# Performance work log

Hardware: AMD Instinct MI355X
Metric: run time of the kernel (lower is better)

## Reference

```python
"""Two layers of a hybrid diffusion / flow-matching backbone over latent tokens with an un-noised context prefix.

Each layer: adaLN-modulated RMSNorm -> ONE combined input projection whose columns are partitioned into
three parallel head groups (differential attention | FNet Fourier mixing | Conformer convolution module) ->
concatenation over head groups -> ONE output projection -> gated residual; then adaLN-modulated RMSNorm ->
SwiGLU FFN -> gated residual. Context tokens use the same weights, are modulated by c_ctx, and read only
context tokens; latent queries attend in one softmax to all latent keys plus all context keys.

Inputs: x (BATCH, SEQ, D_MODEL), c (BATCH, D_MODEL), ctx (BATCH, CTX_LEN, D_MODEL), c_ctx (D_MODEL,),
plus per-layer parameters stacked along a leading DEPTH axis.
Output: latent stream (BATCH, SEQ, D_MODEL) after the final RMSNorm.
"""
import math
import jax
import jax.numpy as jnp
from jax import lax

D_MODEL = 1024
BATCH = 8
SEQ = 2048
DEPTH = 2

GRID_W = 64
CTX_LEN = 256

ATTN_QK_DIM = 64
ATTN_V_DIM = 2 * ATTN_QK_DIM
ATTN_WIDTH = D_MODEL // 2
ATTN_HEADS = ATTN_WIDTH // ATTN_V_DIM
QK_WIDTH = ATTN_HEADS * ATTN_QK_DIM
FOURIER_WIDTH = D_MODEL // 4
FOURIER_GROUPS = 4
FOURIER_GROUP_DIM = FOURIER_WIDTH // FOURIER_GROUPS
CONV_WIDTH = D_MODEL // 4
CONV_GROUPS = 4
CONV_GROUP_DIM = CONV_WIDTH // CONV_GROUPS
CONV_K = 31
MIX_WIDTH = ATTN_WIDTH + FOURIER_WIDTH + CONV_WIDTH
IN_WIDTH = 4 * QK_WIDTH + ATTN_WIDTH + FOURIER_WIDTH + 2 * CONV_WIDTH
D_FF = -(-8 * D_MODEL // (3 * 256)) * 256
Q_BLOCK = 128
ROPE_BASE = 10000.0
EPS = 1e-6


def rms_norm(x, g):
    xf = x.astype(jnp.float32)
    y = xf * lax.rsqrt(jnp.mean(xf * xf, axis=-1, keepdims=True) + EPS)
    return (y * g.astype(jnp.float32)).astype(x.dtype)


def axial_rope_tables(rows):
    row = jnp.repeat(jnp.arange(rows, dtype=jnp.float32), GRID_W)
    col = jnp.tile(jnp.arange(GRID_W, dtype=jnp.float32), rows)
    n_freq = ATTN_QK_DIM // 4
    inv_freq = ROPE_BASE ** (-jnp.arange(n_freq, dtype=jnp.float32) / n_freq)
    ang = jnp.concatenate([row[:, None] * inv_freq, col[:, None] * inv_freq], axis=-1)
    return jnp.cos(ang), jnp.sin(ang)


def apply_axial_rope(x, cos, sin):
    b, n, h, d = x.shape
    xr = x.reshape(b, n, h, 2, 2, d // 4)
    x1, x2 = xr[..., 0, :], xr[..., 1, :]
    cs = cos.reshape(1, n, 1, 2, d // 4).astype(x.dtype)
    sn = sin.reshape(1, n, 1, 2, d // 4).astype(x.dtype)
    out = jnp.stack([x1 * cs - x2 * sn, x2 * cs + x1 * sn], axis=-2)
    return out.reshape(b, n, h, d)


def diff_attention(q1, q2, k1, k2, v, lam):
    scale = ATTN_QK_DIM ** -0.5
    s1 = jnp.einsum('bhqd,bhkd->bhqk', q1, k1, preferred_element_type=jnp.float32) * scale
    s2 = jnp.einsum('bhqd,bhkd->bhqk', q2, k2, preferred_element_type=jnp.float32) * scale
    p = jax.nn.softmax(s1, axis=-1) - lam * jax.nn.softmax(s2, axis=-1)
    return jnp.einsum('bhqk,bhkv->bhqv', p.astype(v.dtype), v)


def blocked_diff_attention(q1, q2, k1, k2, v, lam):
    b, h, n, dk = q1.shape
    nblk = n // Q_BLOCK
    def to_blocks(q):
        return q.reshape(b, h, nblk, Q_BLOCK, dk).transpose(2, 0, 1, 3, 4)
    out = lax.map(lambda qs: diff_attention(qs[0], qs[1], k1, k2, v, lam), (to_blocks(q1), to_blocks(q2)))
    return out.transpose(1, 2, 0, 3, 4).reshape(b, h, n, ATTN_V_DIM)


def fourier_mix(u, w_f):
    b, n, _ = u.shape
    ug = u.astype(jnp.float32).reshape(b, n, FOURIER_GROUPS, FOURIER_GROUP_DIM)
    f = jnp.fft.fftn(ug, axes=(1, 3), norm='ortho').real.astype(u.dtype)
    y = jnp.einsum('bngc,gcd->bngd', f, w_f)
    return y.reshape(b, n, FOURIER_WIDTH)


def conformer_conv(u, conv_w, conv_b, ln_g, ln_b, w_pw2):
    b, n, _ = u.shape
    a, gate = jnp.split(u, 2, axis=-1)
    z = a * jax.nn.sigmoid(gate)
    z = lax.conv_general_dilated(z, conv_w[:, None, :].astype(z.dtype), window_strides=(1,),
                                 padding=[(CONV_K // 2, CONV_K // 2)],
                                 dimension_numbers=('NWC', 'WIO', 'NWC'),
                                 feature_group_count=CONV_WIDTH) + conv_b
    zf = z.astype(jnp.float32).reshape(b, n, CONV_GROUPS, CONV_GROUP_DIM)
    mu = jnp.mean(zf, axis=-1, keepdims=True)
    var = jnp.mean(jnp.square(zf - mu), axis=-1, keepdims=True)
    zn = ((zf - mu) * lax.rsqrt(var + EPS)).reshape(b, n, CONV_WIDTH)
    zn = zn * ln_g.astype(jnp.float32) + ln_b.astype(jnp.float32)
    return jax.nn.silu(zn).astype(u.dtype) @ w_pw2


def hybrid_mixer(h_lat, h_ctx, cos, sin, w_in, lq1, lk1, lq2, lk2, subln_g, w_fourier,
                 conv_w, conv_b, ln_g, ln_b, w_conv_out, w_out, layer_idx, need_ctx_out):
    lam_init = 0.8 - 0.6 * math.exp(-0.3 * layer_idx)
    lam = (jnp.exp(jnp.sum(lq1.astype(jnp.float32) * lk1.astype(jnp.float32)))
           - jnp.exp(jnp.sum(lq2.astype(jnp.float32) * lk2.astype(jnp.float32))) + lam_init)
    split_at = (QK_WIDTH, 2 * QK_WIDTH, 3 * QK_WIDTH, 4 * QK_WIDTH, 4 * QK_WIDTH + ATTN_WIDTH,
                4 * QK_WIDTH + ATTN_WIDTH + FOURIER_WIDTH)

    def project(h):
        return jnp.split(h @ w_in, split_at, axis=-1)

    def heads(t, dh):
        b, n, _ = t.shape
        return t.reshape(b, n, ATTN_HEADS, dh)

    def plain(t, dh):
        return heads(t, dh).transpose(0, 2, 1, 3)

    def rope(t):
        return apply_axial_rope(heads(t, ATTN_QK_DIM), cos, sin).transpose(0, 2, 1, 3)

    q1l, q2l, k1l, k2l, vl, ufl, ucl = project(h_lat)
    q1c, q2c, k1c, k2c, vc, ufc, ucc = project(h_ctx)
    k1_ctx, k2_ctx, v_ctx = plain(k1c, ATTN_QK_DIM), plain(k2c, ATTN_QK_DIM), plain(vc, ATTN_V_DIM)
    k1_all = jnp.concatenate([k1_ctx, rope(k1l)], axis=2)
    k2_all = jnp.concatenate([k2_ctx, rope(k2l)], axis=2)
    v_all = jnp.concatenate([v_ctx, plain(vl, ATTN_V_DIM)], axis=2)
    o_lat = blocked_diff_attention(rope(q1l), rope(q2l), k1_all, k2_all, v_all, lam)

    def finish(o_attn, uf, uc):
        o = rms_norm(o_attn, subln_g) * (1.0 - lam_init)
        b, h, n, dv = o.shape
        o = o.transpose(0, 2, 1, 3).reshape(b, n, h * dv)
        yf = fourier_mix(uf, w_fourier)
        yc = conformer_conv(uc, conv_w, conv_b, ln_g, ln_b, w_conv_out)
        return jnp.concatenate([o, yf, yc], axis=-1) @ w_out

    y_lat = finish(o_lat, ufl, ucl)
    y_ctx = None
    if need_ctx_out:
        o_ctx = diff_attention(plain(q1c, ATTN_QK_DIM), plain(q2c, ATTN_QK_DIM), k1_ctx, k2_ctx, v_ctx, lam)
        y_ctx = finish(o_ctx, ufc, ucc)
    return y_lat, y_ctx


def swiglu(h, w1, w3, w2):
    return (jax.nn.silu(h @ w1) * (h @ w3)) @ w2


def setup_inputs(seed: int = 0) -> dict:
    key = jax.random.key(seed)
    ks = jax.random.split(key, 25)
    f32 = jnp.float32
    D = D_MODEL

    def nrm(k, shape, s):
        return jax.random.normal(k, shape, f32) * s

    return {
        'x': nrm(ks[0], (BATCH, SEQ, D), 1.0),
        'c': nrm(ks[1], (BATCH, D), 1.0),
        'ctx': nrm(ks[2], (BATCH, CTX_LEN, D), 1.0),
        'c_ctx': nrm(ks[3], (D,), 1.0),
        'w_ada': nrm(ks[4], (DEPTH, D, 6 * D), 0.5 * D ** -0.5),
        'b_ada': nrm(ks[5], (DEPTH, 6 * D), 0.02),
        'norm1_g': 1.0 + nrm(ks[6], (DEPTH, D), 0.05),
        'norm2_g': 1.0 + nrm(ks[7], (DEPTH, D), 0.05),
        'w_in': nrm(ks[8], (DEPTH, D, IN_WIDTH), D ** -0.5),
        'lam_q1': nrm(ks[9], (DEPTH, ATTN_QK_DIM), 0.1),
        'lam_k1': nrm(ks[10], (DEPTH, ATTN_QK_DIM), 0.1),
        'lam_q2': nrm(ks[11], (DEPTH, ATTN_QK_DIM), 0.1),
        'lam_k2': nrm(ks[12], (DEPTH, ATTN_QK_DIM), 0.1),
        'subln_g': 1.0 + nrm(ks[13], (DEPTH, ATTN_V_DIM), 0.05),
        'w_fourier': nrm(ks[14], (DEPTH, FOURIER_GROUPS, FOURIER_GROUP_DIM, FOURIER_GROUP_DIM), FOURIER_GROUP_DIM ** -0.5),
        'conv_w': nrm(ks[15], (DEPTH, CONV_K, CONV_WIDTH), CONV_K ** -0.5),
        'conv_b': nrm(ks[16], (DEPTH, CONV_WIDTH), 0.02),
        'conv_ln_g': 1.0 + nrm(ks[17], (DEPTH, CONV_WIDTH), 0.05),
        'conv_ln_b': nrm(ks[18], (DEPTH, CONV_WIDTH), 0.02),
        'w_conv_out': nrm(ks[19], (DEPTH, CONV_WIDTH, CONV_WIDTH), CONV_WIDTH ** -0.5),
        'w_out': nrm(ks[20], (DEPTH, MIX_WIDTH, D), MIX_WIDTH ** -0.5),
        'w_ffn1': nrm(ks[21], (DEPTH, D, D_FF), D ** -0.5),
        'w_ffn3': nrm(ks[22], (DEPTH, D, D_FF), D ** -0.5),
        'w_ffn2': nrm(ks[23], (DEPTH, D_FF, D), D_FF ** -0.5),
        'final_g': 1.0 + nrm(ks[24], (D,), 0.05),
    }


def reference(x, c, ctx, c_ctx, w_ada, b_ada, norm1_g, norm2_g, w_in, lam_q1, lam_k1, lam_q2, lam_k2,
              subln_g, w_fourier, conv_w, conv_b, conv_ln_g, conv_ln_b, w_conv_out, w_out,
              w_ffn1, w_ffn3, w_ffn2, final_g):
    n_lat = x.shape[1]
    rows = n_lat // GRID_W
    cos, sin = axial_rope_tables(rows)
    for l in range(DEPTH):
        last = l == DEPTH - 1
        mod_lat = (jax.nn.silu(c) @ w_ada[l] + b_ada[l])[:, None, :]
        mod_ctx = (jax.nn.silu(c_ctx) @ w_ada[l] + b_ada[l])[None, None, :]
        sh1, sc1, g1, sh2, sc2, g2 = jnp.split(mod_lat, 6, axis=-1)
        csh1, csc1, cg1, csh2, csc2, cg2 = jnp.split(mod_ctx, 6, axis=-1)
        h_lat = rms_norm(x, norm1_g[l]) * (1.0 + sc1) + sh1
        h_ctx = rms_norm(ctx, norm1_g[l]) * (1.0 + csc1) + csh1
        y_lat, y_ctx = hybrid_mixer(h_lat, h_ctx, cos, sin, w_in[l], lam_q1[l], lam_k1[l], lam_q2[l], lam_k2[l],
                                    subln_g[l], w_fourier[l], conv_w[l], conv_b[l], conv_ln_g[l], conv_ln_b[l],
                                    w_conv_out[l], w_out[l], l, not last)
        x = x + g1 * y_lat
        h_lat = rms_norm(x, norm2_g[l]) * (1.0 + sc2) + sh2
        x = x + g2 * swiglu(h_lat, w_ffn1[l], w_ffn3[l], w_ffn2[l])
        if not last:
            ctx = ctx + cg1 * y_ctx
            h_ctx = rms_norm(ctx, norm2_g[l]) * (1.0 + csc2) + csh2
            ctx = ctx + cg2 * swiglu(h_ctx, w_ffn1[l], w_ffn3[l], w_ffn2[l])
    return rms_norm(x, final_g)
```

## Files before the change

kernel.hip:

```cpp
#include <hip/hip_runtime.h>
#include <hip/hip_cooperative_groups.h>
#include <cstdint>
#include <cstdio>
namespace cg = cooperative_groups;
#ifndef PROBE
#define PROBE 0
#endif

#define LAS __attribute__((address_space(3)))
typedef unsigned short bf16_t;
typedef short bf16x8 __attribute__((ext_vector_type(8)));
typedef float f32x4 __attribute__((ext_vector_type(4)));
typedef float f32x16 __attribute__((ext_vector_type(16)));
typedef unsigned u32x4 __attribute__((ext_vector_type(4)));
typedef unsigned u32x2 __attribute__((ext_vector_type(2)));

constexpr int NB = 8, SEQ = 2048, DM = 1024, CTXL = 256, NLAT = NB * SEQ, NCTX = NB * CTXL, MTOT = NLAT + NCTX;
constexpr int INW = 2560, INW_SRC = 2304, DFF = 2816, N13 = 2 * DFF, KCAT = CTXL + SEQ;
constexpr float EPSV = 1e-6f;
constexpr float QSCALE = 0.125f * 1.4426950408889634f;
constexpr int LDS_BYTES = 147456;
constexpr int XCD_BAR_WORDS_C = 3456;

constexpr size_t MiB = 1u << 20;
constexpr size_t WS_WIN = 0, WS_WOUT = 10 * MiB, WS_W13 = 14 * MiB, WS_W2 = 36 * MiB, WS_WSM = 47 * MiB, WS_DFTL = 48 * MiB, WS_DFTC = 64 * MiB;
constexpr size_t WS_MOD = 64 * MiB + 256 * 1024, WS_ROPE = 64 * MiB + 768 * 1024, WS_XCTX = 65 * MiB, WS_H = 73 * MiB, WS_R = 109 * MiB;
constexpr size_t WS_Q1 = WS_R, WS_Q2 = WS_R + 9 * MiB, WS_K1 = WS_R + 18 * MiB, WS_K2 = WS_R + 27 * MiB, WS_VT = WS_R + 36 * MiB, WS_TTL = WS_R + 54 * MiB,
                 WS_TTC = WS_R + 70 * MiB, WS_UC = WS_R + 72 * MiB, WS_MIX = WS_R + 90 * MiB, WS_ACT = WS_R, WS_END = WS_R + 131 * MiB;
constexpr size_t MOD_BYTES = 2 * 9 * 6144 * 4;
constexpr int WSM_L = 256 * 512 + 256 * 256;
constexpr size_t WS_BAR = 64 * MiB + 704 * 1024, WS_PCNT = WS_BAR + 14336, ZERO_BYTES = WS_PCNT + 2 * 64 * 256 - WS_MOD;

struct Params {
    const float *x, *c, *ctx, *c_ctx, *w_ada, *b_ada, *norm1_g, *norm2_g, *w_in, *lam_q1, *lam_k1, *lam_q2, *lam_k2, *subln_g, *w_fourier, *conv_w, *conv_b,
        *conv_ln_g, *conv_ln_b, *w_conv_out, *w_out, *w_ffn1, *w_ffn3, *w_ffn2, *final_g;
    float* out; unsigned char* ws;
};

__device__ __forceinline__ unsigned cvt_pk_bf16(float lo, float hi) { unsigned r; asm("v_cvt_pk_bf16_f32 %0, %1, %2" : "=v"(r) : "v"(lo), "v"(hi)); return r; }
__device__ __forceinline__ u32x2 pack4(f32x4 v) { u32x2 w; w.x = cvt_pk_bf16(v[0], v[1]); w.y = cvt_pk_bf16(v[2], v[3]); return w; }
__device__ __forceinline__ bf16_t f2bf(float v) { return (bf16_t)(cvt_pk_bf16(v, 0.f) & 0xffffu); }
__device__ __forceinline__ float wave_sum(float v) {
#pragma unroll
    for (int o = 1; o < 64; o <<= 1) v += __shfl_xor(v, o);
    return v;
}
__device__ __forceinline__ int fresh_tid() { int t = threadIdx.x; asm volatile("" : "+v"(t)); return t; }
__device__ __forceinline__ float max3f(float a, float b, float c) { float r; asm("v_max3_f32 %0, %1, %2, %3" : "=v"(r) : "v"(a), "v"(b), "v"(c)); return r; }
__device__ __forceinline__ float sigmoidf_(float v) { return __builtin_amdgcn_rcpf(1.f + __expf(-v)); }


#define XB_TMO      128
#define XB_XCNT(j)  (256  + 64 * (j))
#define XB_XSUB(j)  (1280 + 64 * (j))
// ... 142 lines not shown
    if (wr == 1) PG8_BAR;
    PG8_WAIT_V(2); PG8_BAR;
    PG8_STAGE(PG8_SB(1, 0), cB + kstep, voffB); PG8_STAGE(PG8_SA(1, 0), cA + kstep, voffA); PG8_STAGE(PG8_SB(1, 1), cB + hstepB + kstep, voffB);
    PG8_WAIT_V(6); PG8_BAR;
    for (;;) {
        const bool has_next = S.next(ui + 1, nxt);
        const char* nA = has_next ? (const char*)g.A + (size_t)nxt.pm * tstepA + (size_t)nxt.pn * g.a_pn_off * 2 + (size_t)nxt.k0 * 2 : cA; const char* nB = has_next ? (const char*)g.Bt + (size_t)nxt.pn * tstepB + (size_t)nxt.k0 * 2 : cB;
        const int ntc = cur.nt < 0 ? nt : cur.nt;
        for (int t = 0; t < ntc; t += 2) {
            const bool last = (t == ntc - 2);
            const char* a1 = cA + (size_t)(t + 1) * kstep;
            const char* a2 = last ? nA : cA + (size_t)(t + 2) * kstep; const char* b2 = last ? nB : cB + (size_t)(t + 2) * kstep;
            const char* a3 = a2 + kstep; const char* b3 = b2 + kstep;
            PG8_LDB(B0, 0, 0); PG8_LDB(B1, 0, 1); PG8_SCHED; PG8_LDA(At, 0, 0); PG8_STAGE(PG8_SA(1, 1), a1 + hstepA, voffA);
            PG8_WAIT_V(8); PG8_WAIT_L(0); PG8_BAR; PG8_MMA(0, 0, At, B0); PG8_MMA(0, 1, At, B1); PG8_BAR; PG8_SCHED;
            PG8_LDA(At, 0, 1); PG8_STAGE(PG8_SB(0, 0), b2, voffB); PG8_STAGE(PG8_SB(0, 1), b2 + hstepB, voffB); PG8_STAGE(PG8_SA(0, 0), a2, voffA);
            PG8_WAIT_V(8); PG8_WAIT_L(0); PG8_BAR; PG8_MMA(1, 0, At, B0); PG8_MMA(1, 1, At, B1); PG8_BAR; PG8_SCHED;
            PG8_LDB(B0, 1, 0); PG8_LDB(B1, 1, 1); PG8_SCHED; PG8_LDA(At, 1, 0); PG8_STAGE(PG8_SA(0, 1), a2 + hstepA, voffA);
            PG8_WAIT_V(8); PG8_WAIT_L(0); PG8_BAR; PG8_MMA(0, 0, At, B0); PG8_MMA(0, 1, At, B1); PG8_BAR; PG8_SCHED;
            PG8_LDA(At, 1, 1); PG8_STAGE(PG8_SB(1, 0), b3, voffB); PG8_STAGE(PG8_SB(1, 1), b3 + hstepB, voffB); PG8_STAGE(PG8_SA(1, 0), a3, voffA);
            PG8_WAIT_V(8); PG8_WAIT_L(0); PG8_BAR; PG8_MMA(1, 0, At, B0); PG8_MMA(1, 1, At, B1); PG8_BAR; PG8_SCHED;
        }
        if constexpr (ALIGN_EPI) { if (wr == 0) PG8_BAR; }
        if constexpr (!Epi::AFTER_DRAIN) E(acc, cur, wr, wc, fr, fq);
        if (!has_next) break;
#pragma unroll
        for (int a = 0; a < 2; ++a)
#pragma unroll
            for (int b = 0; b < 2; ++b)
#pragma unroll
                for (int m = 0; m < 4; ++m)
#pragma unroll
                    for (int n = 0; n < 2; ++n) acc[a][b][m][n] = (f32x4){0.f, 0.f, 0.f, 0.f};
        cur = nxt; cA = nA; cB = nB; ++ui;
        if constexpr (ALIGN_EPI) { if (wr == 1) PG8_BAR; }
    }
    PG8_WAIT_V(0);
    if constexpr (!ALIGN_EPI) { if (wr == 0) PG8_BAR; }
    PG8_BAR;
    if constexpr (Epi::AFTER_DRAIN) E.fused(acc, cur, wr, wc, fr, fq, lds, wid, lane);
#undef PG8_SA
#undef PG8_SB
#undef PG8_STAGE
#undef PG8_LDA
#undef PG8_LDB
#undef PG8_MMA
#undef PG8_WAIT_V
#undef PG8_WAIT_L
#undef PG8_BAR
#undef PG8_SCHED
}
}

typedef f32x4 Acc[2][2][4][2];

struct EpiInProj {
    static constexpr bool PERM = false;
    static constexpr bool AFTER_DRAIN = false;
    bf16_t *Q1, *Q2, *K1c, *K2c, *VT, *TTl, *TTc, *UC; const float* rope;
    __device__ __forceinline__ void operator()(const Acc& acc, const pg8::Unit& u, int wr, int wc, int fr, int fq) const {
        const int pn = u.pn; const bool lat = u.pm < 64;
#pragma unroll
        for (int ai = 0; ai < 2; ++ai)
#pragma unroll
            for (int m = 0; m < 4; ++m) {
                const int row = u.pm * 256 + ai * 128 + wr * 64 + m * 16 + fr;
                int b, t; if (lat) { b = row >> 11; t = row & 2047; } else { const int rc = row - NLAT; b = rc >> 8; t = rc & 255; }
                const int pos = lat ? CTXL + t : t;
                if (pn < 4) {
                    bf16_t* dst;
                    if (pn == 0) dst = Q1 + (size_t)row * 256; else if (pn == 1) dst = Q2 + (size_t)row * 256;
                    else if (pn == 2) dst = K1c + ((size_t)b * KCAT + pos) * 256; else dst = K2c + ((size_t)b * KCAT + pos) * 256;
                    const float scale = pn < 2 ? QSCALE : 1.f;
                    const int ax = fq >> 1, fh = fq & 1;
                    u32x4 w1, w2;
#pragma unroll
                    for (int bj = 0; bj < 2; ++bj) {
                        f32x4 cs = {1.f, 1.f, 1.f, 1.f}, sn = {0.f, 0.f, 0.f, 0.f};
                        if (lat) { const int pidx = ax ? (t & 63) : (t >> 6); cs = *(const f32x4*)(rope + pidx * 16 + 8 * fh + 4 * bj); sn = *(const f32x4*)(rope + 1024 + pidx * 16 + 8 * fh + 4 * bj); }
                        const f32x4 x1 = acc[ai][bj][m][0], x2 = acc[ai][bj][m][1];
                        const u32x2 p1 = pack4((x1 * cs - x2 * sn) * scale), p2 = pack4((x2 * cs + x1 * sn) * scale);
// ... 13 lines not shown
                } else if (pn < 8) {
                    const int s = pn - 6;
#pragma unroll
                    for (int bj = 0; bj < 2; ++bj)
#pragma unroll
                        for (int n = 0; n < 2; ++n) {
                            const int jf = bj * 128 + wc * 32 + n * 16 + 4 * fq;
                            const f32x4 v = acc[ai][bj][m][n];
                            if (lat) { bf16_t* dst = TTl + (((size_t)b * 256 + jf) * 2 + s) * SEQ + t; dst[0] = f2bf(v[0]); dst[2 * SEQ] = f2bf(v[1]); dst[4 * SEQ] = f2bf(v[2]); dst[6 * SEQ] = f2bf(v[3]); }
                            else { bf16_t* dst = TTc + (((size_t)b * 256 + jf) * 2 + s) * CTXL + t; dst[0] = f2bf(v[0]); dst[2 * CTXL] = f2bf(v[1]); dst[4 * CTXL] = f2bf(v[2]); dst[6 * CTXL] = f2bf(v[3]); }
                        }
                } else {
                    bf16_t* dst = UC + (size_t)row * 512 + (pn - 8) * 256 + wc * 32 + 8 * fq;
#pragma unroll
                    for (int n = 0; n < 2; ++n) { const u32x2 p0 = pack4(acc[ai][0][m][n]), p1 = pack4(acc[ai][1][m][n]); *(u32x4*)(dst + 128 * n) = (u32x4){p0.x, p0.y, p1.x, p1.y}; }
                }
            }
    }
};

struct EpiRes {
    static constexpr bool PERM = false;
    static constexpr bool AFTER_DRAIN = false;
    const float* xin_lat; const float* xin_ctx; float* xout_lat; float* xout_ctx; const float* mod; int goff; float* pb;
    __device__ __forceinline__ void operator()(const Acc& acc, const pg8::Unit& u, int wr, int wc, int fr, int fq) const {
        const int tile0 = u.pm * 256, colb = u.pn * 256 + wc * 32 + 4 * fq, rloc = wr * 64 + fr;
        if (u.flags & 1) {
            float* pq = pb + ((size_t)(u.flags >> 1) * NCTX + (tile0 - NLAT) + rloc) * DM + colb;
#pragma unroll
            for (int ai = 0; ai < 2; ++ai)
#pragma unroll
                for (int m = 0; m < 4; ++m)
#pragma unroll
                    for (int bj = 0; bj < 2; ++bj)
#pragma unroll
                        for (int n = 0; n < 2; ++n) *(f32x4*)(pq + (size_t)(ai * 128 + m * 16) * DM + bj * 128 + n * 16) = acc[ai][bj][m][n];
            return;
        }
        const bool lat = tile0 < NLAT;
        const float* xi = (lat ? xin_lat + (size_t)tile0 * DM : xin_ctx + (size_t)(tile0 - NLAT) * DM) + (size_t)rloc * DM + colb;
        float* xo = (lat ? xout_lat + (size_t)tile0 * DM : xout_ctx + (size_t)(tile0 - NLAT) * DM) + (size_t)rloc * DM + colb;
        const float* gp = mod + (lat ? (tile0 >> 11) : 8) * 6144 + goff + colb;
        f32x4 gt[2][2];
#pragma unroll
        for (int bj = 0; bj < 2; ++bj)
#pragma unroll
            for (int n = 0; n < 2; ++n) gt[bj][n] = *(const f32x4*)(gp + bj * 128 + n * 16);
        f32x4 xv[2][2][2];
#define ER_LOAD(buf, g_) do { const float* xp_ = xi + (size_t)(((g_) >> 2) * 128 + ((g_) & 3) * 16) * DM; \
            _Pragma("unroll") for (int bj = 0; bj < 2; ++bj) _Pragma("unroll") for (int n = 0; n < 2; ++n) xv[buf][bj][n] = *(const f32x4*)(xp_ + bj * 128 + n * 16); } while (0)
        ER_LOAD(0, 0);
#pragma unroll
        for (int g_ = 0; g_ < 8; ++g_) {
            if (g_ + 1 < 8) ER_LOAD((g_ + 1) & 1, g_ + 1);
            float* xq = xo + (size_t)((g_ >> 2) * 128 + (g_ & 3) * 16) * DM;
#pragma unroll
            for (int bj = 0; bj < 2; ++bj)
#pragma unroll
                for (int n = 0; n < 2; ++n) *(f32x4*)(xq + bj * 128 + n * 16) = xv[g_ & 1][bj][n] + gt[bj][n] * acc[g_ >> 2][bj][g_ & 3][n];
        }
#undef ER_LOAD
    }
};

template <int MODE>
struct EpiPanelNorm {
    static constexpr bool PERM = false;
    static constexpr bool AFTER_DRAIN = true;
    const float* xin; float* out; const float* mod; int goff; const float* final_g; unsigned* slots; unsigned* cnt; bf16_t* Hout; int sh_off, sc_off;
    __device__ __forceinline__ void fused(Acc& acc, const pg8::Unit& u, int wr, int wc, int fr, int fq, LAS unsigned char* lds, int wid, int lane) const {
        const int tile0 = u.pm * 256, colb = u.pn * 256 + wc * 32 + 4 * fq, rloc = wr * 64 + fr;
        const float* xi = xin + (size_t)(tile0 + rloc) * DM + colb;
        float* xo = out + (size_t)(tile0 + rloc) * DM + colb;
        const float* gp = mod + (tile0 >> 11) * 6144 + goff + colb;
        f32x4 gt[2][2];
#pragma unroll
        for (int bj = 0; bj < 2; ++bj)
#pragma unroll
            for (int n = 0; n < 2; ++n) gt[bj][n] = *(const f32x4*)(gp + bj * 128 + n * 16);
        f32x4 xv[2][2][2];
#define EF_LOAD(buf, g_) do { const float* xp_ = xi + (size_t)(((g_) >> 2) * 128 + ((g_) & 3) * 16) * DM; \
            _Pragma("unroll") for (int bj = 0; bj < 2; ++bj) _Pragma("unroll") for (int n = 0; n < 2; ++n) xv[buf][bj][n] = *(const f32x4*)(xp_ + bj * 128 + n * 16); } while (0)
        LAS float* P = (LAS float*)lds;
        LAS float* S = (LAS float*)(lds + 4096);
        EF_LOAD(0, 0);
#pragma unroll
        for (int g_ = 0; g_ < 8; ++g_) {
            if (g_ + 1 < 8) EF_LOAD((g_ + 1) & 1, g_ + 1);
            float sq = 0.f;
#pragma unroll
            for (int bj = 0; bj < 2; ++bj)
#pragma unroll
                for (int n = 0; n < 2; ++n) { const f32x4 xn = xv[g_ & 1][bj][n] + gt[bj][n] * acc[g_ >> 2][bj][g_ & 3][n]; acc[g_ >> 2][bj][g_ & 3][n] = xn;
                    if (MODE == 1) *(f32x4*)(xo + (size_t)((g_ >> 2) * 128 + (g_ & 3) * 16) * DM + bj * 128 + n * 16) = xn;
                    sq += (xn[0] * xn[0] + xn[1] * xn[1]) + (xn[2] * xn[2] + xn[3] * xn[3]); }
            sq += __shfl_xor(sq, 16); sq += __shfl_xor(sq, 32);
            if (fq == 0) P[((g_ >> 2) * 128 + wr * 64 + (g_ & 3) * 16 + fr) * 4 + wc] = sq;
        }
#undef EF_LOAD
        asm volatile("s_waitcnt lgkmcnt(0)" ::: "memory"); __builtin_amdgcn_s_barrier(); asm volatile("" ::: "memory");
        const int row = wid * 32 + (lane & 31);
        if (lane < 32) { const float tsum = (P[row * 4 + 0] + P[row * 4 + 1]) + (P[row * 4 + 2] + P[row * 4 + 3]);
            __hip_atomic_store(slots + (size_t)(tile0 + row) * 4 + u.pn, __float_as_uint(tsum), __ATOMIC_RELAXED, __HIP_MEMORY_SCOPE_AGENT); }
        asm volatile("s_waitcnt vmcnt(0)" ::: "memory");
        if (lane == 0) __hip_atomic_fetch_add(cnt + 64 * u.pm, 1u, __ATOMIC_RELAXED, __HIP_MEMORY_SCOPE_AGENT);
        if (wid == 0) {
            unsigned sp = 0;
            while ((unsigned)__builtin_amdgcn_readfirstlane(__hip_atomic_load(cnt + 64 * u.pm, __ATOMIC_RELAXED, __HIP_MEMORY_SCOPE_AGENT)) < 32u) { __builtin_amdgcn_s_sleep(2); if (++sp > (1u << 20)) break; }
            __builtin_amdgcn_fence(__ATOMIC_ACQUIRE, "agent");
        }
        asm volatile("s_waitcnt vmcnt(0) lgkmcnt(0)" ::: "memory"); __builtin_amdgcn_s_barrier(); asm volatile("" ::: "memory");
        if (lane < 32) { float tot = 0.f;
#pragma unroll
            for (int t4 = 0; t4 < 4; ++t4) tot += __uint_as_float(__hip_atomic_load(slots + (size_t)(tile0 + row) * 4 + t4, __ATOMIC_RELAXED, __HIP_MEMORY_SCOPE_AGENT));
            S[row] = __builtin_amdgcn_rsqf(tot * (1.f / DM) + EPSV); }
        asm volatile("s_waitcnt lgkmcnt(0)" ::: "memory"); __builtin_amdgcn_s_barrier(); asm volatile("" ::: "memory");
        f32x4 fg[2][2], sc[2][2], sh[2][2];
#pragma unroll
        for (int bj = 0; bj < 2; ++bj)
#pragma unroll
            for (int n = 0; n < 2; ++n) { fg[bj][n] = *(const f32x4*)(final_g + colb + bj * 128 + n * 16);
                if (MODE == 1) { const float* mp = mod + (tile0 >> 11) * 6144 + colb + bj * 128 + n * 16; sc[bj][n] = *(const f32x4*)(mp + sc_off) + 1.f; sh[bj][n] = *(const f32x4*)(mp + sh_off); } }
#pragma unroll
        for (int g_ = 0; g_ < 8; ++g_) {
            const float rs = S[(g_ >> 2) * 128 + wr * 64 + (g_ & 3) * 16 + fr];
            const size_t ro = (size_t)((g_ >> 2) * 128 + (g_ & 3) * 16) * DM;
#pragma unroll
            for (int bj = 0; bj < 2; ++bj)
#pragma unroll
                for (int n = 0; n < 2; ++n) {
                    const f32x4 y = (acc[g_ >> 2][bj][g_ & 3][n] * rs) * fg[bj][n];
                    if (MODE == 0) *(f32x4*)(xo + ro + bj * 128 + n * 16) = y;
                    else *(u32x2*)(Hout + (size_t)(tile0 + rloc) * DM + colb + ro + bj * 128 + n * 16) = pack4(y * sc[bj][n] + sh[bj][n]);
                }
        }
    }
};

struct EpiFfn13 {
    static constexpr bool PERM = false;
    static constexpr bool AFTER_DRAIN = false;
    bf16_t* ACT;
    __device__ __forceinline__ void operator()(const Acc& acc, const pg8::Unit& u, int wr, int wc, int fr, int fq) const {
#pragma unroll
        for (int ai = 0; ai < 2; ++ai)
#pragma unroll
            for (int m = 0; m < 4; ++m) {
                const int row = u.pm * 256 + ai * 128 + wr * 64 + m * 16 + fr;
                u32x4 w;
#pragma unroll
                for (int bj = 0; bj < 2; ++bj) {
                    const f32x4 a = acc[ai][bj][m][0], b = acc[ai][bj][m][1]; f32x4 o;
#pragma unroll
                    for (int j = 0; j < 4; ++j) o[j] = a[j] * sigmoidf_(a[j]) * b[j];
                    const u32x2 pk = pack4(o);
                    if (bj == 0) { w.x = pk.x; w.y = pk.y; } else { w.z = pk.x; w.w = pk.y; }
                }
                *(u32x4*)(ACT + (size_t)row * DFF + 128 * u.pn + 32 * wc + 8 * fq) = w;
            }
    }
};

struct EpiMix {
    static constexpr bool PERM = true;
    static constexpr bool AFTER_DRAIN = false;
    bf16_t* out; int pitch, col0, tok_base, tok_pn_step, col_pn_step;
    __device__ __forceinline__ void operator()(const Acc& acc, const pg8::Unit& u, int wr, int wc, int fr, int fq) const {
#pragma unroll
        for (int ai = 0; ai < 2; ++ai)
#pragma unroll
            for (int m = 0; m < 4; ++m) {
                const int row = u.pm * 256 + ai * 128 + wr * 64 + m * 16 + fr;
                bf16_t* dst = out + (size_t)(tok_base + u.pn * tok_pn_step + row) * pitch + col0 + u.pn * col_pn_step + wc * 32 + 8 * fq;
#pragma unroll
                for (int bj = 0; bj < 2; ++bj) { const u32x2 p0 = pack4(acc[ai][bj][m][0]), p1 = pack4(acc[ai][bj][m][1]); *(u32x4*)(dst + bj * 128) = (u32x4){p0.x, p0.y, p1.x, p1.y}; }
            }
    }
};

namespace att {
constexpr int VP = 144, OFF_K1 = 0, OFF_K2 = 8192, OFF_VT = 16384, BUFSZ = 16384 + 128 * VP;
struct Args { const bf16_t *Q1, *Q2, *K1c, *K2c, *VT; bf16_t* MIXA; const float* subln; float lam, omli; };

__device__ __forceinline__ void attn_unit(LAS unsigned char* lds, const Args& A, int b, int h, int qrow0, int nkt) {
    const int tid = fresh_tid(), lane = tid & 63, r32 = lane & 31, hi = lane >> 5;
    const int wid = __builtin_amdgcn_readfirstlane(tid >> 6), map = wid >> 2, qg = wid & 3;
    const bf16_t* Qm = map ? A.Q2 : A.Q1;
    bf16x8 qf[4];
// ... 303 lines not shown
#pragma unroll
            for (int hh = 0; hh < 2; ++hh) { const int k = k0 + hh * 64 + lane; const float cv = (b < 8) ? p.c[b * DM + k] : p.c_ctx[k]; sv[b][hh] = cv * sigmoidf_(cv); }
        float ac[9];
#pragma unroll
        for (int b = 0; b < 9; ++b) ac[b] = 0.f;
        const float* wp = p.w_ada + ((size_t)l * DM + k0) * 6144 + col;
#pragma unroll
        for (int hh = 0; hh < 2; ++hh) {
#pragma unroll 8
            for (int kk = 0; kk < 64; ++kk) {
                const float wv = wp[(size_t)(hh * 64 + kk) * 6144];
#pragma unroll
                for (int b = 0; b < 9; ++b) ac[b] += __int_as_float(__builtin_amdgcn_readlane(__float_as_int(sv[b][hh]), kk)) * wv;
            }
        }
        const float bias = (kc == 0) ? p.b_ada[l * 6144 + col] : 0.f;
        float* mod = (float*)(ws + WS_MOD) + (size_t)l * 9 * 6144;
#pragma unroll
        for (int b = 0; b < 9; ++b) atomicAdd(mod + b * 6144 + col, ac[b] + bias);
    }
}

__device__ __forceinline__ void norm_phase(const float* xlat, const float* xctx, const float* gvec, const float* mod, int sh_off, int sc_off, bf16_t* H, int nrows,
                                           const float* part, const float* pgate, float* xctx_out) {
    const int tid = fresh_tid(), lane = tid & 63, gw = blockIdx.x * 8 + (tid >> 6), NGW = gridDim.x * 8;
    f32x4 vn[4];
#define NORM_LOADX(dst, r_) do { const int r__ = (r_); const float* xr_ = r__ < NLAT ? xlat + (size_t)r__ * DM : xctx + (size_t)(r__ - NLAT) * DM; \
        _Pragma("unroll") for (int j = 0; j < 4; ++j) dst[j] = *(const f32x4*)(xr_ + 4 * lane + 256 * j); } while (0)
    if (gw < nrows) NORM_LOADX(vn, gw);
    for (int row = gw; row < nrows; row += NGW) {
        const int bb = row < NLAT ? row >> 11 : 8;
        f32x4 v[4]; float ss = 0.f;
#pragma unroll
        for (int j = 0; j < 4; ++j) v[j] = vn[j];
        if (row + NGW < nrows) NORM_LOADX(vn, row + NGW);
        const float* mp = mod + bb * 6144;
        f32x4 gg[4], sc[4], sh[4];
#pragma unroll
        for (int j = 0; j < 4; ++j) { const int col = 4 * lane + 256 * j; gg[j] = *(const f32x4*)(gvec + col); sc[j] = *(const f32x4*)(mp + sc_off + col); sh[j] = *(const f32x4*)(mp + sh_off + col); }
        if (part != nullptr && row >= NLAT) {
#pragma unroll
            for (int j = 0; j < 4; ++j) {
                const size_t o = (size_t)(row - NLAT) * DM + 4 * lane + 256 * j;
                const f32x4 ps = (*(const f32x4*)(part + o) + *(const f32x4*)(part + (size_t)NCTX * DM + o)) + (*(const f32x4*)(part + (size_t)2 * NCTX * DM + o) + *(const f32x4*)(part + (size_t)3 * NCTX * DM + o));
                v[j] = v[j] + *(const f32x4*)(pgate + 4 * lane + 256 * j) * ps;
                *(f32x4*)(xctx_out + o) = v[j];
            }
        }
// ... 21 lines not shown
    bf16_t* Q1 = (bf16_t*)(ws + WS_Q1); bf16_t* Q2 = (bf16_t*)(ws + WS_Q2); bf16_t* K1c = (bf16_t*)(ws + WS_K1); bf16_t* K2c = (bf16_t*)(ws + WS_K2);
    bf16_t* VT = (bf16_t*)(ws + WS_VT); bf16_t* TTl = (bf16_t*)(ws + WS_TTL); bf16_t* TTc = (bf16_t*)(ws + WS_TTC); bf16_t* UC = (bf16_t*)(ws + WS_UC);
    bf16_t* MIXA = (bf16_t*)(ws + WS_MIX); bf16_t* ACT = (bf16_t*)(ws + WS_ACT);
    float* PB1 = (float*)(ws + WS_R); float* PB2 = (float*)(ws + WS_R + 99 * MiB);
    bf16_t* FP = (bf16_t*)(ws + WS_H);
    float* XL = p.out; float* XC = (float*)(ws + WS_XCTX);
    const float* rope = (const float*)(ws + WS_ROPE);

    volatile LAS unsigned* bst = (volatile LAS unsigned*)(lds + LDS_BYTES - 64);
    if (threadIdx.x < 2) bst[threadIdx.x] = 0u;
    __syncthreads();
    const XcdBarrier xbar = xcd_barrier_post((unsigned*)(ws + WS_BAR), bst);
#define GSYNC() xcd_barrier(xbar)

    prep_phase(p, lds);
    grid.sync();

#pragma unroll 1
    for (int l = 0; l < 2; ++l) {
        const float* mod = (const float*)(ws + WS_MOD) + (size_t)l * 9 * 6144;
        const float* xin_l = l == 0 ? p.x : XL; const float* xin_c = l == 0 ? p.ctx : XC;
        const int mrows = l == 0 ? MTOT : NLAT;
        if (PROBE == 3) { for (int rep = 0; rep < 8; ++rep) GSYNC(); }
        norm_phase(xin_l, xin_c, p.norm1_g + l * DM, mod, 0, 1024, H, MTOT, l == 1 ? PB2 : nullptr, (const float*)(ws + WS_MOD) + 8 * 6144 + 5120, XC);
        GSYNC();
        for (int rep = 0; rep < (PROBE == 4 ? 2 : 1); ++rep) {
            if (rep) GSYNC();
            pg8::Gemm g{H, (const bf16_t*)(ws + WS_WIN) + (size_t)l * INW * DM, MTOT, INW, DM, DM, DM, 0};
            pg8::StaticOrder S; S.init(MTOT, INW, G, cu);
            EpiInProj E{Q1, Q2, K1c, K2c, VT, TTl, TTc, UC, rope};
            pg8::gemm_phase<EpiInProj, pg8::StaticOrder, true>(lds, g, S, E);
        }
        GSYNC();
        for (int rep = 0; rep < (PROBE == 1 ? 2 : 1); ++rep) {
            if (rep) GSYNC();
            const float li = 0.8f - 0.6f * __expf(-0.3f * (float)l);
            float lam;
            { const int lane = fresh_tid() & 63;
              const float s1 = wave_sum(p.lam_q1[l * 64 + lane] * p.lam_k1[l * 64 + lane]), s2 = wave_sum(p.lam_q2[l * 64 + lane] * p.lam_k2[l * 64 + lane]);
              lam = expf(s1) - expf(s2) + li; }
            att::Args A{Q1, Q2, K1c, K2c, VT, MIXA, p.subln_g + l * 128, lam, 1.f - li};
            const int n_att = 512 + (l == 0 ? 64 : 0);
            for (int u = cu; u < n_att; u += G) {
                if (u < 512) att::attn_unit(lds, A, u >> 6, (u >> 4) & 3, (u >> 6) * SEQ + (u & 15) * 128, 36);
                else { const int v = u - 512; att::attn_unit(lds, A, v >> 3, (v >> 1) & 3, NLAT + (v >> 3) * CTXL + (v & 1) * 128, 4); }
            }
#pragma unroll 1
// ... 18 lines not shown
                if (sidx >= 0) for (int it = sidx; it < n_conv; it += 128) conv_item(p, lds, l, it, UC, MIXA);
            } else for (int it = cu; it < n_conv; it += G) conv_item(p, lds, l, it, UC, MIXA);
        }
        GSYNC();
        {
            const bf16_t* wsm = (const bf16_t*)(ws + WS_WSM) + (size_t)l * WSM_L;
            {
                pg8::Gemm g{FP, wsm, mrows, 256, 512, 512, 512, 0};
                pg8::OffsetOrder S; S.init(mrows, 256, G, cu, 0);
                EpiMix E{MIXA, DM, 512, 0, 0, 0};
                pg8::gemm_phase<EpiMix, pg8::OffsetOrder, true>(lds, g, S, E);
            }
            {
                pg8::Gemm g{MIXA + 768, wsm + 256 * 512, mrows, 256, 256, DM, 256, 0};
                pg8::OffsetOrder S; S.init(mrows, 256, G, cu, 72);
                EpiMix E{MIXA, DM, 768, 0, 0, 0};
                pg8::gemm_phase<EpiMix, pg8::OffsetOrder, true>(lds, g, S, E);
            }
        }
        GSYNC();
        {
            pg8::Gemm g{MIXA, (const bf16_t*)(ws + WS_WOUT) + (size_t)l * DM * DM, mrows, DM, DM, DM, DM, 0};
            EpiRes E{xin_l, xin_c, XL, XC, mod, 2048, PB1};
            if (l == 0) { pg8::CtxSplitOrder S; S.init(DM, DM, G, cu); pg8::gemm_phase<EpiRes, pg8::CtxSplitOrder, true>(lds, g, S, E); }
            else if (G == 256) {
                pg8::StaticOrder S; S.init(mrows, DM, G, cu);
                EpiPanelNorm<1> EN{xin_l, XL, mod, 2048, p.norm2_g + l * DM, (unsigned*)(ws + WS_R), (unsigned*)(ws + WS_PCNT) + 64 * 64, H, 3072, 4096};
                pg8::gemm_phase<EpiPanelNorm<1>, pg8::StaticOrder, true>(lds, g, S, EN);
            }
            else { pg8::StaticOrder S; S.init(mrows, DM, G, cu); pg8::gemm_phase<EpiRes, pg8::StaticOrder, true>(lds, g, S, E); }
        }
        GSYNC();
        if (!(l == 1 && G == 256)) {
        norm_phase(XL, l == 0 ? p.ctx : XC, p.norm2_g + l * DM, mod, 3072, 4096, H, mrows, l == 0 ? PB1 : nullptr, mod + 8 * 6144 + 2048, XC);
        GSYNC();
        }
        for (int rep = 0; rep < (PROBE == 2 ? 2 : 1); ++rep) {
            if (rep) GSYNC();
            pg8::Gemm g{H, (const bf16_t*)(ws + WS_W13) + (size_t)l * N13 * DM, mrows, N13, DM, DM, DM, 0};
            pg8::StaticOrder S; S.init(mrows, N13, G, cu);
            EpiFfn13 E{ACT};
            pg8::gemm_phase<EpiFfn13, pg8::StaticOrder, true>(lds, g, S, E);
        }
        GSYNC();
        {
            pg8::Gemm g{ACT, (const bf16_t*)(ws + WS_W2) + (size_t)l * DM * DFF, mrows, DM, DFF, DFF, DFF, 0};
            EpiRes E{XL, XC, XL, XC, mod, 5120, PB2};
            if (l == 0) { pg8::CtxSplitOrder S; S.init(DM, DFF, G, cu); pg8::gemm_phase<EpiRes, pg8::CtxSplitOrder, true>(lds, g, S, E); }
            else if (G == 256) {
                pg8::StaticOrder S; S.init(mrows, DM, G, cu);
                EpiPanelNorm<0> EF{XL, XL, mod, 5120, p.final_g, (unsigned*)(ws + WS_H), (unsigned*)(ws + WS_PCNT), nullptr, 0, 0};
                pg8::gemm_phase<EpiPanelNorm<0>, pg8::StaticOrder, true>(lds, g, S, EF);
            }
            else { pg8::StaticOrder S; S.init(mrows, DM, G, cu); pg8::gemm_phase<EpiRes, pg8::StaticOrder, true>(lds, g, S, E); }
        }
        if (!(l == 1 && G == 256)) GSYNC();
    }
    if (G != 256) {
        const int tid = fresh_tid(), lane = tid & 63, gw = blockIdx.x * 8 + (tid >> 6), NGW = gridDim.x * 8;
        f32x4 gg[4], vn[4];
#pragma unroll
        for (int j = 0; j < 4; ++j) { gg[j] = *(const f32x4*)(p.final_g + 4 * lane + 256 * j); vn[j] = *(const f32x4*)(XL + (size_t)gw * DM + 4 * lane + 256 * j); }
        for (int row = gw; row < NLAT; row += NGW) {
            float* xr = XL + (size_t)row * DM;
            f32x4 v[4]; float ss = 0.f;
#pragma unroll
            for (int j = 0; j < 4; ++j) { v[j] = vn[j]; ss += (v[j][0] * v[j][0] + v[j][1] * v[j][1]) + (v[j][2] * v[j][2] + v[j][3] * v[j][3]); }
            if (row + NGW < NLAT) {
#pragma unroll
                for (int j = 0; j < 4; ++j) vn[j] = *(const f32x4*)(xr + (size_t)NGW * DM + 4 * lane + 256 * j);
            }
            const float rstd = __builtin_amdgcn_rsqf(wave_sum(ss) * (1.f / DM) + EPSV);
#pragma unroll
            for (int j = 0; j < 4; ++j) { const int col = 4 * lane + 256 * j; *(f32x4*)(xr + col) = (v[j] * rstd) * gg[j]; }
// ... 27 lines not shown
```

Baseline: 1.550 ms.

## Fuse layer-0 residual GEMMs with row RMSNorm via in-loop panel-norm epilogue

For layer 0 at full grid, the out-projection and FFN2 GEMMs now use a new epilogue. It writes context split-K partials as before and applies a cross-tile panel RMSNorm plus adaLN modulation to latent rows directly in the GEMM loop, using LDS scratch and atomic slot counters. The following norm_phase passes then only handle context rows, which removes a full re-read of the latent stream. The panel-norm epilogue is restructured to load x without double-buffering and to load modulation per column group, which reduces register pressure. The cost is extra per-tile synchronisation inside the GEMM loop and more workspace counters.

```diff
diff --git a/kernel.hip b/kernel.hip
--- a/kernel.hip
+++ b/kernel.hip
@@ -29,7 +29,7 @@
                  WS_TTC = WS_R + 70 * MiB, WS_UC = WS_R + 72 * MiB, WS_MIX = WS_R + 90 * MiB, WS_ACT = WS_R, WS_END = WS_R + 131 * MiB;
 constexpr size_t MOD_BYTES = 2 * 9 * 6144 * 4;
 constexpr int WSM_L = 256 * 512 + 256 * 256;
-constexpr size_t WS_BAR = 64 * MiB + 704 * 1024, WS_PCNT = WS_BAR + 14336, ZERO_BYTES = WS_PCNT + 2 * 64 * 256 - WS_MOD;
+constexpr size_t WS_BAR = 64 * MiB + 704 * 1024, WS_PCNT = 64 * MiB + 784 * 1024, ZERO_BYTES = WS_PCNT + 4 * 64 * 256 - WS_MOD;
 
 struct Params {
     const float *x, *c, *ctx, *c_ctx, *w_ada, *b_ada, *norm1_g, *norm2_g, *w_in, *lam_q1, *lam_k1, *lam_q2, *lam_k2, *subln_g, *w_fourier, *conv_w, *conv_b,
@@ -218,7 +218,7 @@
             PG8_WAIT_V(8); PG8_WAIT_L(0); PG8_BAR; PG8_MMA(1, 0, At, B0); PG8_MMA(1, 1, At, B1); PG8_BAR; PG8_SCHED;
         }
         if constexpr (ALIGN_EPI) { if (wr == 0) PG8_BAR; }
-        if constexpr (!Epi::AFTER_DRAIN) E(acc, cur, wr, wc, fr, fq);
+        if constexpr (!Epi::AFTER_DRAIN) { if constexpr (Epi::LOOP_LDS) E.loop(acc, cur, wr, wc, fr, fq, lds + 131072, wid, lane); else E(acc, cur, wr, wc, fr, fq); }
         if (!has_next) break;
 #pragma unroll
         for (int a = 0; a < 2; ++a)
@@ -253,6 +253,7 @@
 struct EpiInProj {
     static constexpr bool PERM = false;
     static constexpr bool AFTER_DRAIN = false;
+    static constexpr bool LOOP_LDS = false;
     bf16_t *Q1, *Q2, *K1c, *K2c, *VT, *TTl, *TTc, *UC; const float* rope;
     __device__ __forceinline__ void operator()(const Acc& acc, const pg8::Unit& u, int wr, int wc, int fr, int fq) const {
         const int pn = u.pn; const bool lat = u.pm < 64;
@@ -312,6 +313,7 @@
 struct EpiRes {
     static constexpr bool PERM = false;
     static constexpr bool AFTER_DRAIN = false;
+    static constexpr bool LOOP_LDS = false;
     const float* xin_lat; const float* xin_ctx; float* xout_lat; float* xout_ctx; const float* mod; int goff; float* pb;
     __device__ __forceinline__ void operator()(const Acc& acc, const pg8::Unit& u, int wr, int wc, int fr, int fq) const {
         const int tile0 = u.pm * 256, colb = u.pn * 256 + wc * 32 + 4 * fq, rloc = wr * 64 + fr;
@@ -357,7 +359,8 @@
 struct EpiPanelNorm {
     static constexpr bool PERM = false;
     static constexpr bool AFTER_DRAIN = true;
-    const float* xin; float* out; const float* mod; int goff; const float* final_g; unsigned* slots; unsigned* cnt; bf16_t* Hout; int sh_off, sc_off;
+    static constexpr bool LOOP_LDS = false;
+    const float* xin; float* out; const float* mod; int goff; const float* final_g; unsigned* slots; unsigned* cnt; bf16_t* Hout; int sh_off, sc_off; const float* modn;
     __device__ __forceinline__ void fused(Acc& acc, const pg8::Unit& u, int wr, int wc, int fr, int fq, LAS unsigned char* lds, int wid, int lane) const {
         const int tile0 = u.pm * 256, colb = u.pn * 256 + wc * 32 + 4 * fq, rloc = wr * 64 + fr;
         const float* xi = xin + (size_t)(tile0 + rloc) * DM + colb;
@@ -368,20 +371,19 @@
         for (int bj = 0; bj < 2; ++bj)
 #pragma unroll
             for (int n = 0; n < 2; ++n) gt[bj][n] = *(const f32x4*)(gp + bj * 128 + n * 16);
-        f32x4 xv[2][2][2];
+        f32x4 xv[1][2][2];
 #define EF_LOAD(buf, g_) do { const float* xp_ = xi + (size_t)(((g_) >> 2) * 128 + ((g_) & 3) * 16) * DM; \
             _Pragma("unroll") for (int bj = 0; bj < 2; ++bj) _Pragma("unroll") for (int n = 0; n < 2; ++n) xv[buf][bj][n] = *(const f32x4*)(xp_ + bj * 128 + n * 16); } while (0)
         LAS float* P = (LAS float*)lds;
         LAS float* S = (LAS float*)(lds + 4096);
-        EF_LOAD(0, 0);
 #pragma unroll
         for (int g_ = 0; g_ < 8; ++g_) {
-            if (g_ + 1 < 8) EF_LOAD((g_ + 1) & 1, g_ + 1);
+            EF_LOAD(0, g_);
             float sq = 0.f;
 #pragma unroll
             for (int bj = 0; bj < 2; ++bj)
 #pragma unroll
-                for (int n = 0; n < 2; ++n) { const f32x4 xn = xv[g_ & 1][bj][n] + gt[bj][n] * acc[g_ >> 2][bj][g_ & 3][n]; acc[g_ >> 2][bj][g_ & 3][n] = xn;
+                for (int n = 0; n < 2; ++n) { const f32x4 xn = xv[0][bj][n] + gt[bj][n] * acc[g_ >> 2][bj][g_ & 3][n]; acc[g_ >> 2][bj][g_ & 3][n] = xn;
                     if (MODE == 1) *(f32x4*)(xo + (size_t)((g_ >> 2) * 128 + (g_ & 3) * 16) * DM + bj * 128 + n * 16) = xn;
                     sq += (xn[0] * xn[0] + xn[1] * xn[1]) + (xn[2] * xn[2] + xn[3] * xn[3]); }
             sq += __shfl_xor(sq, 16); sq += __shfl_xor(sq, 32);
@@ -405,31 +407,50 @@
             for (int t4 = 0; t4 < 4; ++t4) tot += __uint_as_float(__hip_atomic_load(slots + (size_t)(tile0 + row) * 4 + t4, __ATOMIC_RELAXED, __HIP_MEMORY_SCOPE_AGENT));
             S[row] = __builtin_amdgcn_rsqf(tot * (1.f / DM) + EPSV); }
         asm volatile("s_waitcnt lgkmcnt(0)" ::: "memory"); __builtin_amdgcn_s_barrier(); asm volatile("" ::: "memory");
-        f32x4 fg[2][2], sc[2][2], sh[2][2];
 #pragma unroll
         for (int bj = 0; bj < 2; ++bj)
 #pragma unroll
-            for (int n = 0; n < 2; ++n) { fg[bj][n] = *(const f32x4*)(final_g + colb + bj * 128 + n * 16);
-                if (MODE == 1) { const float* mp = mod + (tile0 >> 11) * 6144 + colb + bj * 128 + n * 16; sc[bj][n] = *(const f32x4*)(mp + sc_off) + 1.f; sh[bj][n] = *(const f32x4*)(mp + sh_off); } }
-#pragma unroll
-        for (int g_ = 0; g_ < 8; ++g_) {
-            const float rs = S[(g_ >> 2) * 128 + wr * 64 + (g_ & 3) * 16 + fr];
-            const size_t ro = (size_t)((g_ >> 2) * 128 + (g_ & 3) * 16) * DM;
-#pragma unroll
-            for (int bj = 0; bj < 2; ++bj)
-#pragma unroll
-                for (int n = 0; n < 2; ++n) {
-                    const f32x4 y = (acc[g_ >> 2][bj][g_ & 3][n] * rs) * fg[bj][n];
+            for (int n = 0; n < 2; ++n) {
+                const f32x4 fg = *(const f32x4*)(final_g + colb + bj * 128 + n * 16);
+                f32x4 sc = {1.f, 1.f, 1.f, 1.f}, sh = {0.f, 0.f, 0.f, 0.f};
+                if (MODE == 1) { const float* mp = modn + (tile0 >> 11) * 6144 + colb + bj * 128 + n * 16; sc = *(const f32x4*)(mp + sc_off) + 1.f; sh = *(const f32x4*)(mp + sh_off); }
+#pragma unroll
+                for (int g_ = 0; g_ < 8; ++g_) {
+                    const float rs = S[(g_ >> 2) * 128 + wr * 64 + (g_ & 3) * 16 + fr];
+                    const size_t ro = (size_t)((g_ >> 2) * 128 + (g_ & 3) * 16) * DM;
+                    const f32x4 y = (acc[g_ >> 2][bj][g_ & 3][n] * rs) * fg;
                     if (MODE == 0) *(f32x4*)(xo + ro + bj * 128 + n * 16) = y;
-                    else *(u32x2*)(Hout + (size_t)(tile0 + rloc) * DM + colb + ro + bj * 128 + n * 16) = pack4(y * sc[bj][n] + sh[bj][n]);
+                    else *(u32x2*)(Hout + (size_t)(tile0 + rloc) * DM + colb + ro + bj * 128 + n * 16) = pack4(y * sc + sh);
                 }
-        }
+            }
+    }
+};
+
+struct EpiResNormL0 {
+    static constexpr bool PERM = false;
+    static constexpr bool AFTER_DRAIN = false;
+    static constexpr bool LOOP_LDS = true;
+    EpiPanelNorm<1> pn_; float* pb;
+    __device__ __forceinline__ void loop(Acc& acc, const pg8::Unit& u, int wr, int wc, int fr, int fq, LAS unsigned char* lds, int wid, int lane) const {
+        if (u.flags & 1) {
+            const int tile0 = u.pm * 256, colb = u.pn * 256 + wc * 32 + 4 * fq, rloc = wr * 64 + fr;
+            float* pq = pb + ((size_t)(u.flags >> 1) * NCTX + (tile0 - NLAT) + rloc) * DM + colb;
+#pragma unroll
+            for (int ai = 0; ai < 2; ++ai)
+#pragma unroll
+                for (int m = 0; m < 4; ++m)
+#pragma unroll
+                    for (int bj = 0; bj < 2; ++bj)
+#pragma unroll
+                        for (int n = 0; n < 2; ++n) *(f32x4*)(pq + (size_t)(ai * 128 + m * 16) * DM + bj * 128 + n * 16) = acc[ai][bj][m][n];
+        } else pn_.fused(acc, u, wr, wc, fr, fq, lds, wid, lane);
     }
 };
 
 struct EpiFfn13 {
     static constexpr bool PERM = false;
     static constexpr bool AFTER_DRAIN = false;
+    static constexpr bool LOOP_LDS = false;
     bf16_t* ACT;
     __device__ __forceinline__ void operator()(const Acc& acc, const pg8::Unit& u, int wr, int wc, int fr, int fq) const {
 #pragma unroll
@@ -454,6 +475,7 @@
 struct EpiMix {
     static constexpr bool PERM = true;
     static constexpr bool AFTER_DRAIN = false;
+    static constexpr bool LOOP_LDS = false;
     bf16_t* out; int pitch, col0, tok_base, tok_pn_step, col_pn_step;
     __device__ __forceinline__ void operator()(const Acc& acc, const pg8::Unit& u, int wr, int wc, int fr, int fq) const {
 #pragma unroll
@@ -803,8 +825,8 @@
 }
 
 __device__ __forceinline__ void norm_phase(const float* xlat, const float* xctx, const float* gvec, const float* mod, int sh_off, int sc_off, bf16_t* H, int nrows,
-                                           const float* part, const float* pgate, float* xctx_out) {
-    const int tid = fresh_tid(), lane = tid & 63, gw = blockIdx.x * 8 + (tid >> 6), NGW = gridDim.x * 8;
+                                           const float* part, const float* pgate, float* xctx_out, int row_lo) {
+    const int tid = fresh_tid(), lane = tid & 63, gw = row_lo + blockIdx.x * 8 + (tid >> 6), NGW = gridDim.x * 8;
     f32x4 vn[4];
 #define NORM_LOADX(dst, r_) do { const int r__ = (r_); const float* xr_ = r__ < NLAT ? xlat + (size_t)r__ * DM : xctx + (size_t)(r__ - NLAT) * DM; \
         _Pragma("unroll") for (int j = 0; j < 4; ++j) dst[j] = *(const f32x4*)(xr_ + 4 * lane + 256 * j); } while (0)
@@ -872,7 +894,7 @@
         const float* xin_l = l == 0 ? p.x : XL; const float* xin_c = l == 0 ? p.ctx : XC;
         const int mrows = l == 0 ? MTOT : NLAT;
         if (PROBE == 3) { for (int rep = 0; rep < 8; ++rep) GSYNC(); }
-        norm_phase(xin_l, xin_c, p.norm1_g + l * DM, mod, 0, 1024, H, MTOT, l == 1 ? PB2 : nullptr, (const float*)(ws + WS_MOD) + 8 * 6144 + 5120, XC);
+        norm_phase(xin_l, xin_c, p.norm1_g + l * DM, mod, 0, 1024, H, MTOT, l == 1 ? PB2 : nullptr, (const float*)(ws + WS_MOD) + 8 * 6144 + 5120, XC, (l == 1 && G == 256) ? NLAT : 0);
         GSYNC();
         for (int rep = 0; rep < (PROBE == 4 ? 2 : 1); ++rep) {
             if (rep) GSYNC();
@@ -937,17 +959,22 @@
         {
             pg8::Gemm g{MIXA, (const bf16_t*)(ws + WS_WOUT) + (size_t)l * DM * DM, mrows, DM, DM, DM, DM, 0};
             EpiRes E{xin_l, xin_c, XL, XC, mod, 2048, PB1};
-            if (l == 0) { pg8::CtxSplitOrder S; S.init(DM, DM, G, cu); pg8::gemm_phase<EpiRes, pg8::CtxSplitOrder, true>(lds, g, S, E); }
+            if (l == 0 && G == 256) {
+                pg8::CtxSplitOrder S; S.init(DM, DM, G, cu);
+                EpiResNormL0 EL{{xin_l, XL, mod, 2048, p.norm2_g, (unsigned*)(ws + WS_R + 40 * MiB), (unsigned*)(ws + WS_PCNT) + 2 * 64 * 64, H, 3072, 4096, mod}, PB1};
+                pg8::gemm_phase<EpiResNormL0, pg8::CtxSplitOrder, true>(lds, g, S, EL);
+            }
+            else if (l == 0) { pg8::CtxSplitOrder S; S.init(DM, DM, G, cu); pg8::gemm_phase<EpiRes, pg8::CtxSplitOrder, true>(lds, g, S, E); }
             else if (G == 256) {
                 pg8::StaticOrder S; S.init(mrows, DM, G, cu);
-                EpiPanelNorm<1> EN{xin_l, XL, mod, 2048, p.norm2_g + l * DM, (unsigned*)(ws + WS_R), (unsigned*)(ws + WS_PCNT) + 64 * 64, H, 3072, 4096};
+                EpiPanelNorm<1> EN{xin_l, XL, mod, 2048, p.norm2_g + l * DM, (unsigned*)(ws + WS_R), (unsigned*)(ws + WS_PCNT) + 64 * 64, H, 3072, 4096, mod};
                 pg8::gemm_phase<EpiPanelNorm<1>, pg8::StaticOrder, true>(lds, g, S, EN);
             }
             else { pg8::StaticOrder S; S.init(mrows, DM, G, cu); pg8::gemm_phase<EpiRes, pg8::StaticOrder, true>(lds, g, S, E); }
         }
         GSYNC();
         if (!(l == 1 && G == 256)) {
-        norm_phase(XL, l == 0 ? p.ctx : XC, p.norm2_g + l * DM, mod, 3072, 4096, H, mrows, l == 0 ? PB1 : nullptr, mod + 8 * 6144 + 2048, XC);
+        norm_phase(XL, l == 0 ? p.ctx : XC, p.norm2_g + l * DM, mod, 3072, 4096, H, mrows, l == 0 ? PB1 : nullptr, mod + 8 * 6144 + 2048, XC, (l == 0 && G == 256) ? NLAT : 0);
         GSYNC();
         }
         for (int rep = 0; rep < (PROBE == 2 ? 2 : 1); ++rep) {
@@ -961,10 +988,15 @@
         {
             pg8::Gemm g{ACT, (const bf16_t*)(ws + WS_W2) + (size_t)l * DM * DFF, mrows, DM, DFF, DFF, DFF, 0};
             EpiRes E{XL, XC, XL, XC, mod, 5120, PB2};
-            if (l == 0) { pg8::CtxSplitOrder S; S.init(DM, DFF, G, cu); pg8::gemm_phase<EpiRes, pg8::CtxSplitOrder, true>(lds, g, S, E); }
+            if (l == 0 && G == 256) {
+                pg8::CtxSplitOrder S; S.init(DM, DFF, G, cu);
+                EpiResNormL0 EL{{XL, XL, mod, 5120, p.norm1_g + DM, (unsigned*)(ws + 244 * MiB), (unsigned*)(ws + WS_PCNT) + 3 * 64 * 64, H, 0, 1024, mod + 9 * 6144}, PB2};
+                pg8::gemm_phase<EpiResNormL0, pg8::CtxSplitOrder, true>(lds, g, S, EL);
+            }
+            else if (l == 0) { pg8::CtxSplitOrder S; S.init(DM, DFF, G, cu); pg8::gemm_phase<EpiRes, pg8::CtxSplitOrder, true>(lds, g, S, E); }
             else if (G == 256) {
                 pg8::StaticOrder S; S.init(mrows, DM, G, cu);
-                EpiPanelNorm<0> EF{XL, XL, mod, 5120, p.final_g, (unsigned*)(ws + WS_H), (unsigned*)(ws + WS_PCNT), nullptr, 0, 0};
+                EpiPanelNorm<0> EF{XL, XL, mod, 5120, p.final_g, (unsigned*)(ws + WS_H), (unsigned*)(ws + WS_PCNT), nullptr, 0, 0, mod};
                 pg8::gemm_phase<EpiPanelNorm<0>, pg8::StaticOrder, true>(lds, g, S, EF);
             }
             else { pg8::StaticOrder S; S.init(mrows, DM, G, cu); pg8::gemm_phase<EpiRes, pg8::StaticOrder, true>(lds, g, S, E); }
```

Measured after the change: 1.541 ms. About the same (-0.6%).
